# Performance work log

Hardware: AMD Instinct MI355X
Metric: run time of the kernel (lower is better)

## Reference

```python
"""Hybrid decoder trunk: DEPTH layers with parallel head groups (Hymba-style).

Each layer: RMSNorm -> ONE combined input projection whose columns are split into
  [diff-attention q | k | v | RG-LRU x-branch | RG-LRU gate-branch]
  head group A: causal differential attention (4 heads, partial rotary on first 1/4 of head dims)
  head group B: Griffin recurrent block (width-4 causal depthwise conv -> RG-LRU scan, times GeLU gate)
  group outputs concatenated -> ONE output projection -> residual add.
Then RMSNorm -> squared-ReLU MLP -> residual add, then a Gemma-3n style per-layer
input embedding: sigmoid(gate(RMSNorm(h))) * (p[l] @ W) added to the residual.
Final RMSNorm.

Inputs: x (BATCH, SEQ, D_MODEL) f32, p (DEPTH, BATCH, SEQ, 256) f32,
positions (BATCH, SEQ) int32, stacked per-layer weights with leading DEPTH axis.
Output: (BATCH, SEQ, D_MODEL).
"""
import math
import jax, jax.numpy as jnp
from jax import lax

D_MODEL = 1024
BATCH = 16
SEQ = 2048
DEPTH = 4

ATTN_WIDTH = D_MODEL // 2
RNN_WIDTH = D_MODEL - ATTN_WIDTH
DIFF_HEAD_DIM = 64
N_DIFF_HEADS = ATTN_WIDTH // (2 * DIFF_HEAD_DIM)
V_HEAD_DIM = 2 * DIFF_HEAD_DIM
ROT_DIM = DIFF_HEAD_DIM // 4
ROPE_THETA = 500000.0
LRU_BLOCK = 64
N_LRU_BLOCKS = RNN_WIDTH // LRU_BLOCK
CONV_WIDTH = 4
LRU_C = 8.0
D_FF = 4 * D_MODEL
PLE_DIM = 256
Q_BLOCK = 128
EPS = 1e-6
IN_WIDTH = 3 * ATTN_WIDTH + 2 * RNN_WIDTH


def rms_norm(x, g):
    xf = x.astype(jnp.float32)
    y = xf * lax.rsqrt(jnp.mean(xf * xf, axis=-1, keepdims=True) + EPS)
    return (y * g.astype(jnp.float32)).astype(x.dtype)


def partial_rope(x, positions):
    half = ROT_DIM // 2
    inv_freq = ROPE_THETA ** (-jnp.arange(half, dtype=jnp.float32) * 2.0 / ROT_DIM)
    ang = positions.astype(jnp.float32)[..., None] * inv_freq
    cos = jnp.cos(ang)[:, :, None, None, :]
    sin = jnp.sin(ang)[:, :, None, None, :]
    xr = x[..., :ROT_DIM].astype(jnp.float32)
    x1, x2 = xr[..., :half], xr[..., half:]
    rot = jnp.concatenate([x1 * cos - x2 * sin, x2 * cos + x1 * sin], axis=-1)
    return jnp.concatenate([rot.astype(x.dtype), x[..., ROT_DIM:]], axis=-1)


def diff_attention(q, k, v, lam):
    B, S = q.shape[0], q.shape[1]
    nb = S // Q_BLOCK
    scale = DIFF_HEAD_DIM ** -0.5
    qb = q.reshape(B, nb, Q_BLOCK, N_DIFF_HEADS, 2, DIFF_HEAD_DIM).transpose(1, 0, 2, 3, 4, 5)
    q_idx = jnp.arange(S).reshape(nb, Q_BLOCK)
    k_idx = jnp.arange(S)

    def block(args):
        q_blk, qi = args
        s = jnp.einsum('bqhcd,bkhcd->bhcqk', q_blk, k).astype(jnp.float32) * scale
        mask = qi[:, None] >= k_idx[None, :]
        s = jnp.where(mask, s, -jnp.inf)
        pr = jax.nn.softmax(s, axis=-1)
        attn = pr[:, :, 0] - lam * pr[:, :, 1]
        return jnp.einsum('bhqk,bkhe->bqhe', attn.astype(v.dtype), v)

    out = lax.map(block, (qb, q_idx))
    return out.transpose(1, 0, 2, 3, 4).reshape(B, S, N_DIFF_HEADS, V_HEAD_DIM)


def causal_depthwise_conv(x, w, b):
    y = lax.conv_general_dilated(
        x, w[:, None, :].astype(x.dtype), window_strides=(1,),
        padding=[(CONV_WIDTH - 1, 0)],
        dimension_numbers=('NWC', 'WIO', 'NWC'),
        feature_group_count=x.shape[-1])
    return y + b


def rg_lru(x, w_a, b_a, w_x, b_x, lam_param):
    B, S, _ = x.shape
    xb = x.reshape(B, S, N_LRU_BLOCKS, LRU_BLOCK)
    r = jax.nn.sigmoid((jnp.einsum('bsgi,gij->bsgj', xb, w_a).reshape(B, S, RNN_WIDTH) + b_a).astype(jnp.float32))
    i = jax.nn.sigmoid((jnp.einsum('bsgi,gij->bsgj', xb, w_x).reshape(B, S, RNN_WIDTH) + b_x).astype(jnp.float32))
    log_a = -LRU_C * r * jax.nn.softplus(-lam_param.astype(jnp.float32))
    a = jnp.exp(log_a)
    b = jnp.sqrt(-jnp.expm1(2.0 * log_a)) * (i * x.astype(jnp.float32))

    def combine(left, right):
        a_l, b_l = left
        a_r, b_r = right
        return a_l * a_r, a_r * b_l + b_r

    _, h = lax.associative_scan(combine, (a, b), axis=1)
    return h.astype(x.dtype)


def setup_inputs(seed: int = 0) -> dict:
    key = jax.random.key(seed)
    ks = jax.random.split(key, 24)
    f32 = jnp.float32
    nrm = lambda k, shape, s: jax.random.normal(k, shape, f32) * s
    gain = lambda k, shape: 1.0 + 0.05 * jax.random.normal(k, shape, f32)
    a0 = jax.random.uniform(ks[15], (DEPTH, RNN_WIDTH), f32, 0.9, 0.999)
    s0 = a0 ** (1.0 / LRU_C)
    lru_lambda = jnp.log(s0) - jnp.log1p(-s0)
    positions = jnp.broadcast_to(jnp.arange(SEQ, dtype=jnp.int32)[None, :], (BATCH, SEQ))
    return {
        'x': nrm(ks[0], (BATCH, SEQ, D_MODEL), 1.0),
        'p': nrm(ks[1], (DEPTH, BATCH, SEQ, PLE_DIM), 1.0),
        'positions': positions,
        'w_in': nrm(ks[2], (DEPTH, D_MODEL, IN_WIDTH), D_MODEL ** -0.5),
        'w_out': nrm(ks[3], (DEPTH, D_MODEL, D_MODEL), D_MODEL ** -0.5),
        'g_mix': gain(ks[4], (DEPTH, D_MODEL)),
        'g_subln': gain(ks[5], (DEPTH, V_HEAD_DIM)),
        'lam_q': nrm(ks[6], (DEPTH, 2, DIFF_HEAD_DIM), 0.1),
        'lam_k': nrm(ks[7], (DEPTH, 2, DIFF_HEAD_DIM), 0.1),
        'conv_w': nrm(ks[8], (DEPTH, CONV_WIDTH, RNN_WIDTH), CONV_WIDTH ** -0.5),
        'conv_b': nrm(ks[9], (DEPTH, RNN_WIDTH), 0.01),
        'w_gate_a': nrm(ks[10], (DEPTH, N_LRU_BLOCKS, LRU_BLOCK, LRU_BLOCK), LRU_BLOCK ** -0.5),
        'b_gate_a': nrm(ks[11], (DEPTH, RNN_WIDTH), 0.01),
        'w_gate_x': nrm(ks[12], (DEPTH, N_LRU_BLOCKS, LRU_BLOCK, LRU_BLOCK), LRU_BLOCK ** -0.5),
        'b_gate_x': nrm(ks[13], (DEPTH, RNN_WIDTH), 0.01),
        'lru_lambda': lru_lambda,
        'g_mlp': gain(ks[14], (DEPTH, D_MODEL)),
        'w_mlp_in': nrm(ks[16], (DEPTH, D_MODEL, D_FF), D_MODEL ** -0.5),
        'w_mlp_out': nrm(ks[17], (DEPTH, D_FF, D_MODEL), D_FF ** -0.5),
        'g_ple': gain(ks[18], (DEPTH, D_MODEL)),
        'w_ple_gate': nrm(ks[19], (DEPTH, D_MODEL, D_MODEL), D_MODEL ** -0.5),
        'w_ple_proj': nrm(ks[20], (DEPTH, PLE_DIM, D_MODEL), PLE_DIM ** -0.5),
        'g_final': gain(ks[21], (D_MODEL,)),
    }


def reference(x, p, positions, w_in, w_out, g_mix, g_subln, lam_q, lam_k, conv_w, conv_b,
              w_gate_a, b_gate_a, w_gate_x, b_gate_x, lru_lambda, g_mlp, w_mlp_in, w_mlp_out,
              g_ple, w_ple_gate, w_ple_proj, g_final):
    B, S, _ = x.shape
    h = x
    A, R = ATTN_WIDTH, RNN_WIDTH
    for l in range(DEPTH):
        hn = rms_norm(h, g_mix[l])
        proj = hn @ w_in[l]
        q, k, v, xr, gr = jnp.split(proj, [A, 2 * A, 3 * A, 3 * A + R], axis=-1)
        q = partial_rope(q.reshape(B, S, N_DIFF_HEADS, 2, DIFF_HEAD_DIM), positions)
        k = partial_rope(k.reshape(B, S, N_DIFF_HEADS, 2, DIFF_HEAD_DIM), positions)
        v = v.reshape(B, S, N_DIFF_HEADS, V_HEAD_DIM)
        lam_init = 0.8 - 0.6 * math.exp(-0.3 * l)
        dots = jnp.sum(lam_q[l].astype(jnp.float32) * lam_k[l].astype(jnp.float32), axis=-1)
        lam = jnp.exp(dots[0]) - jnp.exp(dots[1]) + lam_init
        o = diff_attention(q, k, v, lam)
        o = (rms_norm(o, g_subln[l]) * (1.0 - lam_init)).reshape(B, S, A)
        xc = causal_depthwise_conv(xr, conv_w[l], conv_b[l])
        y = rg_lru(xc, w_gate_a[l], b_gate_a[l], w_gate_x[l], b_gate_x[l], lru_lambda[l])
        y = y * jax.nn.gelu(gr)
        h = h + jnp.concatenate([o, y], axis=-1) @ w_out[l]
        hm = rms_norm(h, g_mlp[l])
        h = h + jnp.square(jax.nn.relu(hm @ w_mlp_in[l])) @ w_mlp_out[l]
        gate = jax.nn.sigmoid(rms_norm(h, g_ple[l]) @ w_ple_gate[l])
        h = h + gate * (p[l] @ w_ple_proj[l])
    return rms_norm(h, g_final)
```

## Files before the change

### kernel.hip

```cpp
#include <hip/hip_runtime.h>
#include <cstdio>
#include <cstdint>
__device__ __forceinline__ int tid_opaque() { int t = threadIdx.x; asm volatile("" : "+v"(t)); return t; }
namespace pg8 {
#define PG8_LAS __attribute__((address_space(3)))
typedef unsigned short bf16_t;
typedef short bf16x8 __attribute__((ext_vector_type(8)));
typedef float f32x4 __attribute__((ext_vector_type(4)));
typedef unsigned u32x4 __attribute__((ext_vector_type(4)));
constexpr int BM = 256, BK = 64, HALF = 128, HTB = HALF * BK * 2  , STAGE_BYTES = 8 * HTB, NXCD = 8, WGM = 8;

__host__ __device__ __forceinline__ int lds_byte(int r, int c) { const int st = (r >> 4) * 2 + (c >> 5), rr = r & 15, cc = c & 31, ob = rr * 64 + cc * 2; return st * 1024 + (ob ^ (((ob >> 9) & 1) << 5)); }
__host__ __device__ __forceinline__ void stage_rc(int b, int& R, int& C) { const int st = b / 1024, sb = b % 1024, swz = sb ^ (((sb >> 9) & 1) << 5); R = (st >> 1) * 16 + swz / 64; C = (st & 1) * 32 + (swz % 64) / 2; }
__host__ __device__ __forceinline__ int perm32(int rho) { const int n = rho >> 4, i = rho & 15; return 8 * (i >> 2) + 4 * n + (i & 3); }

struct Unit { int pm, pn; };
struct Gemm { const bf16_t* A; const bf16_t* Bt; int M, N, K; };

struct StaticOrder {
    int nM, nN, nwg, G, c;
    __host__ __device__ void init(int M, int N, int G_, int c_) { nM = M / BM; nN = N / BM; nwg = nM * nN; G = G_; c = c_; }
    __host__ __device__ bool next(int i, Unit& u) const {
        const long L = (long)i * G + c; if (L >= nwg) return false;
        int wgid = (int)L; { const int q = nwg / NXCD, r = nwg % NXCD, xcd = wgid % NXCD, off = wgid / NXCD; wgid = (xcd < r ? xcd * (q + 1) : r * (q + 1) + (xcd - r) * q) + off; }
// ... 481 lines not shown
  #pragma unroll
  for(int r=0;r<16;++r)rli[r]=__builtin_amdgcn_rcpf(wsf[32+crow(r,hi)]);
  bf16*Ow=Oh+(long)(q0+wid*QBLK)*PO;
  { bf16*stg=(bf16*)(shm+LDS_OST)+wid*2048;
    #pragma unroll
    for(int r=0;r<16;++r){const int orow=crow(r,hi);
      #pragma unroll
      for(int d0=0;d0<2;++d0)stg[orow*64+d0*32+r32]=__float2bfloat16(o[d0][r]*rli[r]);}
    asm volatile("s_waitcnt lgkmcnt(0)":::"memory");
    #pragma unroll
    for(int i=0;i<4;++i){const int row=i*8+(lane>>3),ch=lane&7; const u32x4 v=*(const u32x4*)(stg+row*64+ch*8); ATTN_STORE16(Ow+(long)row*PO+ch*8,v);} }
  asm volatile("s_waitcnt lgkmcnt(0)\n\ts_barrier":::"memory");
  #undef DMA_K
  #undef DMA_V
  #undef CMASK
  #undef START
  #undef RESC
  #undef ROT
}
constexpr int ATTN_LDS_BYTES=LDS_BYTES;
#undef SBAR
#undef WAIT_BAR
}
#include <hip/hip_cooperative_groups.h>
namespace cg = cooperative_groups;
constexpr int NWAVES = 8;
constexpr int BATCH = 16, SEQ = 2048, D = 1024, DEPTH = 4, FF = 4096, PLE = 256, INW = 2560, AW = 512, RW = 512;
constexpr int M = BATCH * SEQ;
constexpr size_t MiB = 1u << 20;
constexpr size_t WS_CS = 1 * MiB;
constexpr size_t WS_SSQ0 = 3 * MiB, WS_SSQ1 = 5 * MiB;
constexpr size_t WS_W = 8 * MiB, W_LAYER = 25 * MiB + 512 * 1024;
constexpr size_t WO_IN = 0, WO_OUT = 5 * MiB, WO_W1 = 7 * MiB, WO_W2 = 15 * MiB, WO_PG = 23 * MiB, WO_PP = 25 * MiB;
constexpr size_t WS_P16 = 110 * MiB;
constexpr size_t WS_XB0 = 126 * MiB;
constexpr size_t WS_R = 190 * MiB;
constexpr size_t WS_PROJ = WS_R;
constexpr size_t WS_OV = WS_R + 160 * MiB;
constexpr size_t WS_AO = WS_R + 224 * MiB;
constexpr size_t WS_HB = WS_R;
constexpr size_t WS_PP = WS_R;
constexpr size_t WS_END = WS_R + 288 * MiB;
static_assert(WS_W + DEPTH * W_LAYER <= WS_P16 && WS_P16 + (size_t)M * PLE * 2 <= WS_XB0 && WS_XB0 + (size_t)M * D * 2 <= WS_R && WS_HB + (size_t)M * FF * 2 <= WS_END, "d_ws map");
constexpr int RING_BYTES = 131072;
constexpr int LDS_BYTES = 147456;

#define GAS __attribute__((address_space(1)))
#define LAS __attribute__((address_space(3)))
typedef unsigned short bf16;
typedef unsigned v4u __attribute__((ext_vector_type(4)));
typedef float f32x4 __attribute__((ext_vector_type(4)));
typedef short bf16x8 __attribute__((ext_vector_type(8)));
#define LDS_WAIT() asm volatile("s_waitcnt lgkmcnt(0)" ::: "memory")
#define VM_WAIT() asm volatile("s_waitcnt vmcnt(0)" ::: "memory")
__device__ __forceinline__ unsigned f2bf(float f) { unsigned u = __builtin_bit_cast(unsigned, f); return (u + 0x7fffu + ((u >> 16) & 1u)) >> 16; }
__device__ __forceinline__ unsigned pk2(float lo, float hi) { unsigned r; asm("v_cvt_pk_bf16_f32 %0, %1, %2" : "=v"(r) : "v"(lo), "v"(hi)); return r; }
__device__ __forceinline__ float bf2f(unsigned short v) { return __uint_as_float((unsigned)v << 16); }
__device__ __forceinline__ float sigmoid_f(float x) { return __builtin_amdgcn_rcpf(1.f + __builtin_amdgcn_exp2f(-1.4426950408889634f * x)); }

typedef GAS unsigned gu32;
#define RLX_AGENT __ATOMIC_RELAXED, __HIP_MEMORY_SCOPE_AGENT
#define XB_TMO      128
#define XB_XCNT(j)  (256  + 64 * (j))
#define XB_XSUB(j)  (1280 + 64 * (j))
#define XB_XGEN(j)  (2304 + 64 * (j))
#define XB_TOP      3328
#define XB_TOPGEN   3392
#define XCD_BAR_WORDS 3456
#define XB_SPIN_CAP (1u << 18)

__device__ __forceinline__ unsigned xb_ld(unsigned* p)              { return __hip_atomic_load(p, __ATOMIC_RELAXED, __HIP_MEMORY_SCOPE_AGENT); }
__device__ __forceinline__ unsigned xb_add(unsigned* p, unsigned v) { return __hip_atomic_fetch_add(p, v, __ATOMIC_RELAXED, __HIP_MEMORY_SCOPE_AGENT); }
__device__ __forceinline__ unsigned xb_xcc_id() { return (unsigned)__builtin_amdgcn_s_getreg((3 << 11) | 20) & 0xFu; }
#define XB_SPIN(cond, bar) do { unsigned _sp = 0; while (cond) { __builtin_amdgcn_s_sleep(1); \
    if ((++_sp & 255u) == 0u) { if (xb_ld(&(bar)[XB_TMO])) break; if (_sp > XB_SPIN_CAP) { atomicAdd(&(bar)[XB_TMO], 1u); break; } } } } while (0)

struct XcdBarrier {
    unsigned* bar; unsigned x;
    volatile LAS unsigned* st;
};

__device__ __forceinline__ XcdBarrier xcd_barrier_post(unsigned* bar, volatile LAS unsigned* st) {
    XcdBarrier b; b.bar = bar; b.x = xb_xcc_id(); b.st = st;
    if (threadIdx.x == 0) (void)xb_add(&bar[XB_XCNT(b.x)], 1u);
    return b;
}
__device__ __forceinline__ void xcd_barrier_complete(unsigned* bar, unsigned x, unsigned& nloc, unsigned& nx) {
    const unsigned G = gridDim.x * gridDim.y * gridDim.z;
    unsigned sum, cnt, mine, sp = 0u;
    for (;;) {
        sum = 0u; cnt = 0u; mine = 0u;
#pragma unroll
        for (unsigned j = 0; j < 16; ++j) { const unsigned c = xb_ld(&bar[XB_XCNT(j)]); sum += c; cnt += (c > 0u) ? 1u : 0u; mine = (j == x) ? c : mine; }
        if (sum == G) break;
        __builtin_amdgcn_s_sleep(1);
        if ((++sp & 255u) == 0u) { if (xb_ld(&bar[XB_TMO])) break; if (sp > XB_SPIN_CAP) { atomicAdd(&bar[XB_TMO], 1u); break; } }
    }
    nloc = mine > 0u ? mine : 1u; nx = cnt > 0u ? cnt : 1u;
}

__device__ __forceinline__ void xcd_barrier(const XcdBarrier& b) {
    asm volatile("s_waitcnt vmcnt(0)" ::: "memory");
    __syncthreads();
    if (threadIdx.x == 0) {
        unsigned* bar = b.bar;
        __builtin_amdgcn_s_waitcnt(0);
        unsigned nloc = b.st[0], nx = b.st[1];
        if (nloc == 0u) { xcd_barrier_complete(bar, b.x, nloc, nx); b.st[0] = nloc; b.st[1] = nx; }
        const unsigned old = xb_add(&bar[XB_XSUB(b.x)], 1u);
        const unsigned gen = old / nloc;
        if (old + 1u == (gen + 1u) * nloc) {
            __builtin_amdgcn_fence(__ATOMIC_RELEASE, "agent");
            asm volatile("s_waitcnt vmcnt(0)" ::: "memory");
            const unsigned og = xb_add(&bar[XB_TOP], 1u);
            const unsigned tg = og / nx;
            if (og + 1u == (tg + 1u) * nx) xb_add(&bar[XB_TOPGEN], 1u);
            else XB_SPIN(xb_ld(&bar[XB_TOPGEN]) == tg, bar);
            __builtin_amdgcn_fence(__ATOMIC_ACQUIRE, "agent");
            xb_add(&bar[XB_XGEN(b.x)], 1u);
            asm volatile("s_waitcnt vmcnt(0)" ::: "memory");
        } else {
            XB_SPIN(xb_ld(&bar[XB_XGEN(b.x)]) == gen, bar);
            __builtin_amdgcn_fence(__ATOMIC_ACQUIRE, "agent");
            asm volatile("s_waitcnt vmcnt(0)" ::: "memory");
        }
    }
    __syncthreads();
}

struct Frame {
    LAS unsigned char* lds;
    LAS const unsigned long long* tab;
};
struct Who { int tid, lane, wave, vcu, G; };
__device__ __forceinline__ Who who() { Who w; w.tid = tid_opaque(); w.lane = w.tid & 63; w.wave = __builtin_amdgcn_readfirstlane(w.tid >> 6);
    int bx = blockIdx.x, G = gridDim.x; asm volatile("" : "+s"(bx), "+s"(G)); w.G = G; w.vcu = (G % 8 == 0) ? (bx % 8) * (G / 8) + bx / 8 : bx; return w; }
__device__ __forceinline__ int opaque_s(int v) { asm volatile("" : "+s"(v)); return v; }
__device__ __forceinline__ const void* ptab(LAS const unsigned long long* tab, int k) {
    const unsigned long long v = tab[k]; const unsigned lo = __builtin_amdgcn_readfirstlane((unsigned)v), hi = __builtin_amdgcn_readfirstlane((unsigned)(v >> 32));
    return (const void*)(((unsigned long long)hi << 32) | lo);
}
#define FIN(k) ((const float*)ptab(F.tab, (k)))
#define FOUT() ((float*)ptab(F.tab, 23))
#define FWS(off) ((unsigned char*)ptab(F.tab, 24) + (off))
enum { I_X = 0, I_P, I_POS, I_WIN, I_WOUT, I_GMIX, I_GSUBLN, I_LAMQ, I_LAMK, I_CONVW, I_CONVB, I_WGA, I_BGA, I_WGX, I_BGX, I_LRULAM, I_GMLP, I_WMLPIN, I_WMLPOUT, I_GPLE, I_WPLEGATE, I_WPLEPROJ, I_GFINAL };

__device__ __forceinline__ float wave_sum(float v) {
#pragma unroll
    for (int o = 1; o < 64; o <<= 1) v += __shfl_xor(v, o);
    return v;
}
__device__ __forceinline__ void p0_transpose_item(const float* W, const float* gain, int K, int N, bf16* WT, LAS float* scr, int item, int lane) {
    const int nblk = N / 32, kb = item / nblk, nb = item % nblk, k0 = 64 * kb, n0 = 32 * nb;
#pragma unroll 8
    for (int i = 0; i < 32; ++i) { const int kk = 2 * i + (lane >> 5); const float gk = gain ? gain[k0 + kk] : 1.f; scr[kk * 33 + (lane & 31)] = W[(size_t)(k0 + kk) * N + n0 + (lane & 31)] * gk; }
    LDS_WAIT(); asm volatile("" ::: "memory");
    const int c = lane & 7;
#pragma unroll
    for (int j = 0; j < 4; ++j) { const int n = (lane >> 3) + 8 * j; const LAS float* s = scr + (8 * c) * 33 + n;
        v4u o; o.x = pk2(s[0 * 33], s[1 * 33]); o.y = pk2(s[2 * 33], s[3 * 33]); o.z = pk2(s[4 * 33], s[5 * 33]); o.w = pk2(s[6 * 33], s[7 * 33]);
        *(GAS v4u*)(WT + (size_t)(n0 + n) * K + k0 + 8 * c) = o; }
    LDS_WAIT(); asm volatile("" ::: "memory");
}
__device__ __forceinline__ void p0_prologue(Frame& F) {
    const Who W = who();
    LAS float* scr = (LAS float*)(F.lds + W.wave * 16384);
    const int gw = W.vcu * NWAVES + W.wave, NGW = W.G * NWAVES;
    unsigned char* ws = FWS(0);
    const float *w_in = FIN(I_WIN), *w_out = FIN(I_WOUT), *w_mlp_in = FIN(I_WMLPIN), *w_mlp_out = FIN(I_WMLPOUT), *w_ple_gate = FIN(I_WPLEGATE), *w_ple_proj = FIN(I_WPLEPROJ), *g_mix = FIN(I_GMIX), *g_mlp = FIN(I_GMLP), *g_ple = FIN(I_GPLE);
    constexpr int I_IN = (D / 64) * (INW / 32), I_OUT = (D / 64) * (D / 32), I_1 = (D / 64) * (FF / 32), I_2 = (FF / 64) * (D / 32), I_PG = I_OUT, I_PP = (PLE / 64) * (D / 32);
    constexpr int PER_L = I_IN + I_OUT + I_1 + I_2 + I_PG + I_PP;
    for (int it = gw; it < DEPTH * PER_L; it += NGW) {
        const int l = it / PER_L; int r = it % PER_L; bf16* wl = (bf16*)(ws + WS_W + (size_t)l * W_LAYER);
        if (r < I_IN) { p0_transpose_item(w_in + (size_t)l * D * INW, g_mix + l * D, D, INW, (bf16*)((unsigned char*)wl + WO_IN), scr, r, W.lane); continue; } r -= I_IN;
        if (r < I_OUT) { p0_transpose_item(w_out + (size_t)l * D * D, nullptr, D, D, (bf16*)((unsigned char*)wl + WO_OUT), scr, r, W.lane); continue; } r -= I_OUT;
        if (r < I_1) { p0_transpose_item(w_mlp_in + (size_t)l * D * FF, g_mlp + l * D, D, FF, (bf16*)((unsigned char*)wl + WO_W1), scr, r, W.lane); continue; } r -= I_1;
        if (r < I_2) { p0_transpose_item(w_mlp_out + (size_t)l * FF * D, nullptr, FF, D, (bf16*)((unsigned char*)wl + WO_W2), scr, r, W.lane); continue; } r -= I_2;
        if (r < I_PG) { p0_transpose_item(w_ple_gate + (size_t)l * D * D, g_ple + l * D, D, D, (bf16*)((unsigned char*)wl + WO_PG), scr, r, W.lane); continue; } r -= I_PG;
        p0_transpose_item(w_ple_proj + (size_t)l * PLE * D, nullptr, PLE, D, (bf16*)((unsigned char*)wl + WO_PP), scr, r, W.lane);
    }
    const float* x_ = FIN(I_X); float* H_ = FOUT(); bf16* XB1_ = (bf16*)(ws + WS_OV); float* SSQ1_ = (float*)(ws + WS_SSQ1); float* CS_ = (float*)(ws + WS_CS); const int* pos_ = (const int*)FIN(I_POS);
#pragma unroll 2
    for (int m = gw; m < M; m += NGW) {
        const GAS f32x4* xr = (const GAS f32x4*)(x_ + (size_t)m * D) + W.lane;
        GAS unsigned long long* o8 = (GAS unsigned long long*)(XB1_ + (size_t)m * D) + W.lane; float s = 0.f;
#pragma unroll
        for (int j = 0; j < 4; ++j) { const f32x4 v = xr[64 * j]; s += (v.x * v.x + v.y * v.y) + (v.z * v.z + v.w * v.w);
            o8[64 * j] = (unsigned long long)pk2(v.x, v.y) | ((unsigned long long)pk2(v.z, v.w) << 32); }
        s = wave_sum(s);
        if (W.lane < 16) SSQ1_[(size_t)m * 16 + W.lane] = (W.lane == 0) ? s : 0.f;
    }
}
__device__ __forceinline__ void convert_p(Frame& F, int l) {
    const Who W = who();
    const float* src = FIN(I_P) + (size_t)l * M * PLE; bf16* P16_ = (bf16*)FWS(WS_P16);
#pragma unroll 4
    for (size_t e = (size_t)W.vcu * NWAVES * 64 + W.tid; e < (size_t)M * PLE / 8; e += (size_t)W.G * NWAVES * 64) {
        const f32x4 a = *(const GAS f32x4*)(src + e * 8), b = *(const GAS f32x4*)(src + e * 8 + 4);
        v4u o; o.x = pk2(a.x, a.y); o.y = pk2(a.z, a.w); o.z = pk2(b.x, b.y); o.w = pk2(b.z, b.w);
        *(GAS v4u*)(P16_ + e * 8) = o; }
}
__device__ __forceinline__ void final_norm(Frame& F) {
    const Who W = who();
    const int gw = W.vcu * NWAVES + W.wave, NGW = W.G * NWAVES;
    const float* SSQ1_ = (const float*)FWS(WS_SSQ1); float* H_ = FOUT(); const float* gf_ = FIN(I_GFINAL);
    for (int m = gw; m < M; m += NGW) {
        const float rs = pg8::row_rs(SSQ1_, m);
        GAS f32x4* hr = (GAS f32x4*)(H_ + (size_t)m * D) + W.lane; const GAS f32x4* gr = (const GAS f32x4*)gf_ + W.lane;
#pragma unroll
        for (int j = 0; j < 4; ++j) { const f32x4 v = hr[64 * j], g = gr[64 * j]; hr[64 * j] = v * rs * g; }
    }
}

__device__ __forceinline__ void lru_item(Frame& F, int l, int item) {
    const int b = item >> 4, g = (item >> 1) & 7, hf = item & 1;
    const int tid_ = tid_opaque(), lane = tid_ & 63, w = __builtin_amdgcn_readfirstlane(tid_ >> 6), r = lane & 15, q = lane >> 4;
    LAS float* xcs = (LAS float*)(F.lds + w * 4352);
    LAS float* car = (LAS float*)(F.lds + 36864);
    const bf16* pj = (const bf16*)FWS(WS_PROJ) + (size_t)b * SEQ * INW;
    bf16* ao = (bf16*)FWS(WS_AO) + (size_t)b * SEQ * D;
    const int cch = g * 64 + lane;
    const float* conv_w = FIN(I_CONVW);
    const float cw0 = conv_w[(l * 4 + 0) * RW + cch], cw1 = conv_w[(l * 4 + 1) * RW + cch], cw2 = conv_w[(l * 4 + 2) * RW + cch], cw3 = conv_w[(l * 4 + 3) * RW + cch], cb = FIN(I_CONVB)[l * RW + cch];
    bf16x8 Bf[2][2][2];
#pragma unroll
    for (int gate = 0; gate < 2; ++gate) { const float* W = (gate ? FIN(I_WGX) : FIN(I_WGA)) + (size_t)(l * 8 + g) * 64 * 64;
#pragma unroll
        for (int n = 0; n < 2; ++n)
#pragma unroll
            for (int kk = 0; kk < 2; ++kk) { const float* wp = W + (size_t)(32 * kk + 8 * q) * 64 + hf * 32 + 16 * n + r; v4u pw;
                pw.x = pk2(wp[0 * 64], wp[1 * 64]); pw.y = pk2(wp[2 * 64], wp[3 * 64]); pw.z = pk2(wp[4 * 64], wp[5 * 64]); pw.w = pk2(wp[6 * 64], wp[7 * 64]);
                Bf[gate][n][kk] = __builtin_bit_cast(bf16x8, pw); } }
    float ba[2], bx[2], sp8[2];
#pragma unroll
    for (int n = 0; n < 2; ++n) { const int ch = l * RW + g * 64 + hf * 32 + 16 * n + r; ba[n] = FIN(I_BGA)[ch]; bx[n] = FIN(I_BGX)[ch];
        const float z = -FIN(I_LRULAM)[ch]; sp8[n] = 8.f * (fmaxf(z, 0.f) + log1pf(__expf(-fabsf(z)))); }
    float hin[2] = {0.f, 0.f};
    const int t0 = w * 256;
    const bf16* xcol = pj + 3 * AW + cch;
    const bf16* gcol = pj + 3 * AW + RW + g * 64 + hf * 32 + r;
    bf16* ycol = ao + AW + g * 64 + hf * 32 + r;
#pragma unroll 1
    for (int pass = 0; pass < 2; ++pass) {
        float h3 = 0.f, h2 = 0.f, h1 = 0.f;
        if (t0 != 0) { h3 = bf2f(xcol[(size_t)(t0 - 3) * INW]); h2 = bf2f(xcol[(size_t)(t0 - 2) * INW]); h1 = bf2f(xcol[(size_t)(t0 - 1) * INW]); }
        float hrun[2] = {pass ? hin[0] : 0.f, pass ? hin[1] : 0.f}, Arun[2] = {1.f, 1.f};
        unsigned short xq[16];
#pragma unroll
        for (int tt = 0; tt < 16; ++tt) xq[tt] = xcol[(size_t)(t0 + tt) * INW];
#pragma unroll 1
        for (int sc = 0; sc < 16; ++sc) {
            const int ts = t0 + sc * 16, tn = (sc < 15) ? ts + 16 : ts;
            unsigned short xn[16];
#pragma unroll
            for (int tt = 0; tt < 16; ++tt) xn[tt] = xcol[(size_t)(tn + tt) * INW];
            unsigned short gq[2][4];
            if (pass) {
#pragma unroll
                for (int n = 0; n < 2; ++n)
#pragma unroll
                    for (int i = 0; i < 4; ++i) gq[n][i] = gcol[(size_t)(ts + 4 * q + i) * INW + 16 * n];
            } else {
#pragma unroll
                for (int n = 0; n < 2; ++n)
#pragma unroll
                    for (int i = 0; i < 4; ++i) gq[n][i] = 0;
            }
#pragma unroll
            for (int tt = 0; tt < 16; ++tt) { const float xv = bf2f(xq[tt]); const float xc = cb + cw0 * h3 + cw1 * h2 + cw2 * h1 + cw3 * xv; h3 = h2; h2 = h1; h1 = xv; xcs[tt * 68 + lane] = xc; }
            asm volatile("s_waitcnt lgkmcnt(0)" ::: "memory");
            bf16x8 Af[2];
#pragma unroll
            for (int kk = 0; kk < 2; ++kk) { const LAS f32x4* ap = (const LAS f32x4*)(xcs + r * 68 + 32 * kk + 8 * q); const f32x4 a0 = ap[0], a1 = ap[1];
                v4u pw; pw.x = pk2(a0.x, a0.y); pw.y = pk2(a0.z, a0.w); pw.z = pk2(a1.x, a1.y); pw.w = pk2(a1.z, a1.w); Af[kk] = __builtin_bit_cast(bf16x8, pw); }
            f32x4 Da[2], Dx[2];
#pragma unroll
            for (int n = 0; n < 2; ++n) { Da[n] = (f32x4){0.f, 0.f, 0.f, 0.f}; Dx[n] = Da[n];
#pragma unroll
                for (int kk = 0; kk < 2; ++kk) { Da[n] = __builtin_amdgcn_mfma_f32_16x16x32_bf16(Af[kk], Bf[0][n][kk], Da[n], 0, 0, 0); Dx[n] = __builtin_amdgcn_mfma_f32_16x16x32_bf16(Af[kk], Bf[1][n][kk], Dx[n], 0, 0, 0); } }
#pragma unroll
            for (int n = 0; n < 2; ++n) {
                float a[4], bb[4];
#pragma unroll
                for (int i = 0; i < 4; ++i) { const float xcv = xcs[(4 * q + i) * 68 + hf * 32 + 16 * n + r];
                    const float ra = sigmoid_f(Da[n][i] + ba[n]), ix = sigmoid_f(Dx[n][i] + bx[n]);
                    const float la = -ra * sp8[n]; const float av = __builtin_amdgcn_exp2f(1.4426950408889634f * la);
                    const float y2 = 2.f * la;
                    const float ser = -y2 * (1.f + y2 * (0.5f + y2 * (0.16666667f + y2 * (0.041666668f + y2 * 0.008333334f))));
                    const float em = (y2 > -0.25f) ? ser : (1.f - av * av);
                    a[i] = av; bb[i] = __builtin_amdgcn_sqrtf(fmaxf(em, 0.f)) * (ix * xcv); }
                const float Al = (a[0] * a[1]) * (a[2] * a[3]);
                const float Hl = ((bb[0] * a[1] + bb[1]) * a[2] + bb[2]) * a[3] + bb[3];
                const float A0 = __shfl(Al, r), A1 = __shfl(Al, r + 16), A2 = __shfl(Al, r + 32), A3 = __shfl(Al, r + 48);
                const float H0 = __shfl(Hl, r), H1 = __shfl(Hl, r + 16), H2 = __shfl(Hl, r + 32), H3 = __shfl(Hl, r + 48);
                const float c0 = hrun[n], c1 = A0 * c0 + H0, c2 = A1 * c1 + H1, c3 = A2 * c2 + H2, c4 = A3 * c3 + H3;
                hrun[n] = c4; Arun[n] *= (A0 * A1) * (A2 * A3);
                if (pass) { float h = (q == 0) ? c0 : (q == 1) ? c1 : (q == 2) ? c2 : c3;
#pragma unroll
                    for (int i = 0; i < 4; ++i) { h = a[i] * h + bb[i]; const float gv = bf2f(gq[n][i]);
                        const float ge = gv * sigmoid_f(1.5957691216057308f * (gv + 0.044715f * gv * gv * gv));
                        ycol[(size_t)(ts + 4 * q + i) * D + 16 * n] = (bf16)(pk2(h * ge, 0.f) & 0xffffu); } }
            }
#pragma unroll
            for (int tt = 0; tt < 16; ++tt) xq[tt] = xn[tt];
        }
        if (pass == 0) {
            if (q == 0) {
#pragma unroll
                for (int n = 0; n < 2; ++n) { car[w * 64 + n * 16 + r] = Arun[n]; car[w * 64 + 32 + n * 16 + r] = hrun[n]; } }
            __syncthreads();
#pragma unroll
            for (int n = 0; n < 2; ++n) { float h = 0.f; for (int w2 = 0; w2 < w; ++w2) h = car[w2 * 64 + n * 16 + r] * h + car[w2 * 64 + 32 + n * 16 + r]; hin[n] = h; }
        }
    }
    __syncthreads();
}

__device__ __forceinline__ void attn_post(Frame& F, int l, int b, int h, int qb, float lam, float oscale) {
    const int tid_ = tid_opaque(), lane = tid_ & 63, wave_ = __builtin_amdgcn_readfirstlane(tid_ >> 6), rsub = lane >> 4, e8 = (lane & 15) * 8;
    const float* gs = FIN(I_GSUBLN) + l * 128 + e8; const bf16* OV_ = (const bf16*)FWS(WS_OV); bf16* AO_ = (bf16*)FWS(WS_AO); const f32x4 g0 = *(const f32x4*)gs, g1 = *(const f32x4*)(gs + 4);
    const size_t rowbase = (size_t)b * SEQ + qb * 256 + wave_ * 32;
#pragma unroll 4
    for (int it = 0; it < 8; ++it) { const size_t row = rowbase + it * 4 + rsub;
        const v4u a = *(const GAS v4u*)(OV_ + row * D + h * 256 + e8), c = *(const GAS v4u*)(OV_ + row * D + h * 256 + 128 + e8);
        f32x4 d0 = {pg8::bf_lo(a.x) - lam * pg8::bf_lo(c.x), pg8::bf_hi(a.x) - lam * pg8::bf_hi(c.x), pg8::bf_lo(a.y) - lam * pg8::bf_lo(c.y), pg8::bf_hi(a.y) - lam * pg8::bf_hi(c.y)};
        f32x4 d1 = {pg8::bf_lo(a.z) - lam * pg8::bf_lo(c.z), pg8::bf_hi(a.z) - lam * pg8::bf_hi(c.z), pg8::bf_lo(a.w) - lam * pg8::bf_lo(c.w), pg8::bf_hi(a.w) - lam * pg8::bf_hi(c.w)};
        float ss = pg8::sumsq8(d0, d1);
        ss += __shfl_xor(ss, 1); ss += __shfl_xor(ss, 2); ss += __shfl_xor(ss, 4); ss += __shfl_xor(ss, 8);
        const float rs = __builtin_amdgcn_rsqf(ss * (1.f / 128.f) + 1e-6f) * oscale;
        d0 = d0 * rs * g0; d1 = d1 * rs * g1;
        v4u o; o.x = pk2(d0.x, d0.y); o.y = pk2(d0.z, d0.w); o.z = pk2(d1.x, d1.y); o.w = pk2(d1.z, d1.w);
        *(GAS v4u*)(AO_ + row * D + h * 128 + e8) = o; }
}

struct Args { const void* in[23]; float* out; unsigned char* ws; int ph_lo, ph_hi; };
constexpr int N_PHASES = 2 + 6 * DEPTH;
__global__ void __launch_bounds__(NWAVES * 64, 2) hymba_fwd(Args args) {
    extern __shared__ __attribute__((aligned(16))) unsigned char lds[];
    cg::grid_group grid = cg::this_grid();
    Frame F;
    F.lds = (LAS unsigned char*)lds;
    { LAS unsigned long long* tabw = (LAS unsigned long long*)(F.lds + RING_BYTES + 1024);
      if (threadIdx.x == 0) {
#pragma unroll
          for (int k = 0; k < 23; ++k) tabw[k] = (unsigned long long)args.in[k];
          tabw[23] = (unsigned long long)args.out; tabw[24] = (unsigned long long)args.ws; }
      F.tab = tabw; }
    __syncthreads();
    const int lo = args.ph_lo, hi = args.ph_hi;
#define IN(k) (lo <= (k) && (k) < hi)
#define SEAM(k) do { if (IN(k) && IN((k) + 1)) xcd_barrier(bar); } while (0)

    if (blockIdx.x == 0) { unsigned* bw = (unsigned*)args.ws; for (int u = threadIdx.x; u < XCD_BAR_WORDS; u += NWAVES * 64) bw[u] = 0u; }
    if (threadIdx.x < 2) ((volatile LAS unsigned*)(F.lds + RING_BYTES + 2048))[threadIdx.x] = 0u;
    if (IN(0)) { p0_prologue(F); }
    grid.sync();
    XcdBarrier bar = xcd_barrier_post((unsigned*)args.ws, (volatile LAS unsigned*)(F.lds + RING_BYTES + 2048));

#pragma unroll 1
    for (int l_ = 0; l_ < DEPTH; ++l_) {
        const int pb = 1 + 6 * l_;
        if (IN(pb + 0)) {
            const Who W = who(); const int l = opaque_s(l_);
            unsigned char* ws = FWS(0); const unsigned char* wl = ws + WS_W + (size_t)l * W_LAYER;
            pg8::Gemm g{(const bf16*)(ws + WS_OV), (const bf16*)(wl + WO_IN), M, INW, D}; pg8::StaticOrder S; S.init(M, INW, W.G, opaque_s((int)blockIdx.x));
            pg8::EpiIn E{(bf16*)(ws + WS_PROJ), INW, (const float*)(ws + WS_SSQ1), (const int*)FIN(I_POS), attn_body::C2};
            pg8::gemm_phase<pg8::EpiIn, pg8::StaticOrder, true, true>(F.lds, g, S, E);
        }
        SEAM(pb + 0);
        if (IN(pb + 1)) {
            const Who W = who(); const int l = opaque_s(l_);
            float lam, oscale;
            { const float* lq = FIN(I_LAMQ) + l * 128; const float* lk = FIN(I_LAMK) + l * 128;
              const float d0 = wave_sum(lq[W.lane] * lk[W.lane]), d1 = wave_sum(lq[64 + W.lane] * lk[64 + W.lane]);
              const float li = 0.8f - 0.6f * __expf(-0.3f * (float)l); lam = __expf(d0) - __expf(d1) + li; oscale = 1.f - li; }
#if defined(PROBE_ATTN2)
            for (int rep_ = 0; rep_ < 2; ++rep_)
#endif
            for (int item = W.vcu; item < 256; item += W.G) {
                const int bh = item >> 2, s = item & 3, b = bh >> 2, h = bh & 3;
                const attn_body::bf16* pj = (const attn_body::bf16*)((const bf16*)FWS(WS_PROJ) + (size_t)b * SEQ * INW); attn_body::bf16* ov = (attn_body::bf16*)((bf16*)FWS(WS_OV) + (size_t)b * SEQ * D);
#pragma unroll 1
                for (int k = 0; k < 2; ++k) { const int qb = k ? 7 - s : s;
#pragma unroll 1
                    for (int j = 0; j < 4; ++j) { const int c = j >> 1, vh = j & 1;
                        attn_body::attn_unit<8>(qb, pj + (h * 2 + c) * 64, pj + AW + (h * 2 + c) * 64, pj + 2 * AW + h * 128 + vh * 64, ov + h * 256 + c * 128 + vh * 64, (char*)lds); }
                    VM_WAIT(); __syncthreads(); __builtin_amdgcn_fence(__ATOMIC_ACQUIRE, "agent"); VM_WAIT();
                    attn_post(F, l, b, h, qb, lam, oscale);
                }
            }
            __syncthreads();
#if defined(PROBE_LRU2)
            for (int rep_ = 0; rep_ < 2; ++rep_)
#endif
            for (int item = W.vcu; item < 256; item += W.G) lru_item(F, l, item);
        }
        SEAM(pb + 1);
        if (IN(pb + 2)) {
            const Who W = who(); const int l = opaque_s(l_);
            unsigned char* ws = FWS(0); const unsigned char* wl = ws + WS_W + (size_t)l * W_LAYER;
            pg8::Gemm g{(const bf16*)(ws + WS_AO), (const bf16*)(wl + WO_OUT), M, D, D}; pg8::StaticOrder S; S.init(M, D, W.G, opaque_s((int)blockIdx.x));
            float* Hp = FOUT(); pg8::EpiRes E{l == 0 ? FIN(I_X) : (const float*)Hp, Hp, (bf16*)(ws + WS_XB0), (float*)(ws + WS_SSQ0)};
            pg8::gemm_phase<pg8::EpiRes, pg8::StaticOrder, true, true>(F.lds, g, S, E);
        }
        SEAM(pb + 2);
        if (IN(pb + 3)) {
            const Who W = who(); const int l = opaque_s(l_);
            convert_p(F, l);
            unsigned char* ws = FWS(0); const unsigned char* wl = ws + WS_W + (size_t)l * W_LAYER;
            pg8::Gemm g{(const bf16*)(ws + WS_XB0), (const bf16*)(wl + WO_W1), M, FF, D}; pg8::StaticOrder S; S.init(M, FF, W.G, opaque_s((int)blockIdx.x));
            pg8::EpiMlpIn E{(bf16*)(ws + WS_HB), FF, (const float*)(ws + WS_SSQ0)};
            pg8::gemm_phase<pg8::EpiMlpIn, pg8::StaticOrder, true, true>(F.lds, g, S, E);
        }
        SEAM(pb + 3);
        if (IN(pb + 4)) {
            const Who W = who(); const int l = opaque_s(l_);
            unsigned char* ws = FWS(0); const unsigned char* wl = ws + WS_W + (size_t)l * W_LAYER;
            pg8::Gemm g{(const bf16*)(ws + WS_HB), (const bf16*)(wl + WO_W2), M, D, FF}; pg8::StaticOrder S; S.init(M, D, W.G, opaque_s((int)blockIdx.x));
            float* Hp = FOUT(); pg8::EpiRes E{Hp, Hp, (bf16*)(ws + WS_XB0), (float*)(ws + WS_SSQ0)};
            pg8::gemm_phase<pg8::EpiRes, pg8::StaticOrder, true, true>(F.lds, g, S, E);
        }
        SEAM(pb + 4);
        if (IN(pb + 5)) {
            const Who W = who(); const int l = opaque_s(l_);
            { unsigned char* ws = FWS(0); const unsigned char* wl = ws + WS_W + (size_t)l * W_LAYER;
              pg8::Gemm g{(const bf16*)(ws + WS_P16), (const bf16*)(wl + WO_PP), M, D, opaque_s(PLE)}; pg8::StaticOrder S; S.init(M, D, W.G, opaque_s((int)blockIdx.x));
              pg8::EpiPlain E{(bf16*)(ws + WS_PP), D};
              pg8::gemm_phase<pg8::EpiPlain, pg8::StaticOrder, true, true>(F.lds, g, S, E); }
            VM_WAIT(); __syncthreads();
            { unsigned char* ws = FWS(0); const unsigned char* wl = ws + WS_W + (size_t)l * W_LAYER;
              pg8::Gemm g{(const bf16*)(ws + WS_XB0), (const bf16*)(wl + WO_PG), M, D, D}; pg8::StaticOrder S; S.init(M, D, W.G, opaque_s((int)blockIdx.x));
              pg8::EpiPle E{FOUT(), (bf16*)(ws + WS_OV), (const float*)(ws + WS_SSQ0), (float*)(ws + WS_SSQ1), (const bf16*)(ws + WS_PP)};
              pg8::gemm_phase<pg8::EpiPle, pg8::StaticOrder, true, true>(F.lds, g, S, E); }
        }
        SEAM(pb + 5);
    }
    if (IN(N_PHASES - 1)) final_norm(F);
#undef IN
#undef SEAM
}

extern "C" void kernel_launch(void* const* d_in, const int* in_sizes, int n_in, void* d_out, int out_size, void* d_ws, size_t ws_size, hipStream_t stream) {
    static int grid = 0;
    if (grid == 0) {
        if (n_in != 23 || in_sizes[0] != M * D || out_size != M * D || ws_size < WS_END) { fprintf(stderr, "kernel_launch: unexpected shapes: n_in %d in0 %d out %d ws %zu (need %zu); nothing launched\n", n_in, n_in > 0 ? in_sizes[0] : -1, out_size, ws_size, (size_t)WS_END); grid = -1; return; }
        int dev = 0, cus = 0, per_cu = 0;
        if (hipGetDevice(&dev) != hipSuccess || hipDeviceGetAttribute(&cus, hipDeviceAttributeMultiprocessorCount, dev) != hipSuccess) { grid = -1; return; }
        if (hipFuncSetAttribute((const void*)hymba_fwd, hipFuncAttributeMaxDynamicSharedMemorySize, LDS_BYTES) != hipSuccess) { fprintf(stderr, "kernel_launch: hipFuncSetAttribute failed\n"); grid = -1; return; }
        if (hipOccupancyMaxActiveBlocksPerMultiprocessor(&per_cu, (const void*)hymba_fwd, NWAVES * 64, LDS_BYTES) != hipSuccess || per_cu < 1) { fprintf(stderr, "kernel_launch: occupancy query reports %d\n", per_cu); per_cu = 1; }
        (void)hipGetLastError();
        grid = cus * per_cu;
    }
    if (grid < 0) return;
    Args a{};
    for (int i = 0; i < 23; ++i) a.in[i] = d_in[i];
    a.out = (float*)d_out; a.ws = (unsigned char*)d_ws;
#ifndef MK_CUTS
    a.ph_lo = 0; a.ph_hi = N_PHASES;
    void* kargs[] = {&a};
    hipError_t e = hipLaunchCooperativeKernel((const void*)hymba_fwd, dim3(grid), dim3(NWAVES * 64), kargs, LDS_BYTES, stream);
    if (e != hipSuccess) fprintf(stderr, "kernel_launch: cooperative launch failed: %s (grid %d)\n", hipGetErrorString(e), grid);
#else
    for (int ph = 0; ph < N_PHASES; ++ph) { a.ph_lo = ph; a.ph_hi = ph + 1; void* kargs[] = {&a};
        hipError_t e = hipLaunchCooperativeKernel((const void*)hymba_fwd, dim3(grid), dim3(NWAVES * 64), kargs, LDS_BYTES, stream);
        if (e != hipSuccess) { fprintf(stderr, "kernel_launch: launch %d failed: %s\n", ph, hipGetErrorString(e)); break; } }
// ... 3 lines not shown
```

Measured before the change: 6.003 ms.

## Cache RG-LRU gate coefficients in workspace to avoid recomputing the first pass

The RG-LRU scan used to run two full passes, each redoing the causal conv, the gate MFMAs and the transcendentals. Now the first pass stores the per-timestep decay log and input term, packed as bf16 pairs, into a workspace buffer. The second pass reloads them and only does the carry-in scan and the gated output. This trades recomputation for extra global memory traffic, and rounding the coefficients to bf16 adds precision loss in the recurrence. The weight-transpose prologue is also changed: loads are batched into registers and the gain multiply is applied after the LDS transpose with vector loads, and a few unroll pragmas are raised.

```diff
diff --git a/kernel.hip b/kernel.hip
--- a/kernel.hip
+++ b/kernel.hip
@@ -657,13 +657,18 @@
 }
 __device__ __forceinline__ void p0_transpose_item(const float* W, const float* gain, int K, int N, bf16* WT, LAS float* scr, int item, int lane) {
     const int nblk = N / 32, kb = item / nblk, nb = item % nblk, k0 = 64 * kb, n0 = 32 * nb;
-#pragma unroll 8
-    for (int i = 0; i < 32; ++i) { const int kk = 2 * i + (lane >> 5); const float gk = gain ? gain[k0 + kk] : 1.f; scr[kk * 33 + (lane & 31)] = W[(size_t)(k0 + kk) * N + n0 + (lane & 31)] * gk; }
+    const int c = lane & 7;
+    float v[32];
+#pragma unroll
+    for (int i = 0; i < 32; ++i) v[i] = W[(size_t)(k0 + 2 * i + (lane >> 5)) * N + n0 + (lane & 31)];
+    f32x4 ga = {1.f, 1.f, 1.f, 1.f}, gb = ga;
+    if (gain) { ga = *(const f32x4*)(gain + k0 + 8 * c); gb = *(const f32x4*)(gain + k0 + 8 * c + 4); }
+#pragma unroll
+    for (int i = 0; i < 32; ++i) scr[(2 * i + (lane >> 5)) * 33 + (lane & 31)] = v[i];
     LDS_WAIT(); asm volatile("" ::: "memory");
-    const int c = lane & 7;
 #pragma unroll
     for (int j = 0; j < 4; ++j) { const int n = (lane >> 3) + 8 * j; const LAS float* s = scr + (8 * c) * 33 + n;
-        v4u o; o.x = pk2(s[0 * 33], s[1 * 33]); o.y = pk2(s[2 * 33], s[3 * 33]); o.z = pk2(s[4 * 33], s[5 * 33]); o.w = pk2(s[6 * 33], s[7 * 33]);
+        v4u o; o.x = pk2(s[0 * 33] * ga.x, s[1 * 33] * ga.y); o.y = pk2(s[2 * 33] * ga.z, s[3 * 33] * ga.w); o.z = pk2(s[4 * 33] * gb.x, s[5 * 33] * gb.y); o.w = pk2(s[6 * 33] * gb.z, s[7 * 33] * gb.w);
         *(GAS v4u*)(WT + (size_t)(n0 + n) * K + k0 + 8 * c) = o; }
     LDS_WAIT(); asm volatile("" ::: "memory");
 }
@@ -685,7 +690,7 @@
         p0_transpose_item(w_ple_proj + (size_t)l * PLE * D, nullptr, PLE, D, (bf16*)((unsigned char*)wl + WO_PP), scr, r, W.lane);
     }
     const float* x_ = FIN(I_X); float* H_ = FOUT(); bf16* XB1_ = (bf16*)(ws + WS_OV); float* SSQ1_ = (float*)(ws + WS_SSQ1); float* CS_ = (float*)(ws + WS_CS); const int* pos_ = (const int*)FIN(I_POS);
-#pragma unroll 2
+#pragma unroll 4
     for (int m = gw; m < M; m += NGW) {
         const GAS f32x4* xr = (const GAS f32x4*)(x_ + (size_t)m * D) + W.lane;
         GAS unsigned long long* o8 = (GAS unsigned long long*)(XB1_ + (size_t)m * D) + W.lane; float s = 0.f;
@@ -709,6 +714,7 @@
     const Who W = who();
     const int gw = W.vcu * NWAVES + W.wave, NGW = W.G * NWAVES;
     const float* SSQ1_ = (const float*)FWS(WS_SSQ1); float* H_ = FOUT(); const float* gf_ = FIN(I_GFINAL);
+#pragma unroll 4
     for (int m = gw; m < M; m += NGW) {
         const float rs = pg8::row_rs(SSQ1_, m);
         GAS f32x4* hr = (GAS f32x4*)(H_ + (size_t)m * D) + W.lane; const GAS f32x4* gr = (const GAS f32x4*)gf_ + W.lane;
@@ -724,32 +730,32 @@
     LAS float* car = (LAS float*)(F.lds + 36864);
     const bf16* pj = (const bf16*)FWS(WS_PROJ) + (size_t)b * SEQ * INW;
     bf16* ao = (bf16*)FWS(WS_AO) + (size_t)b * SEQ * D;
-    const int cch = g * 64 + lane;
-    const float* conv_w = FIN(I_CONVW);
-    const float cw0 = conv_w[(l * 4 + 0) * RW + cch], cw1 = conv_w[(l * 4 + 1) * RW + cch], cw2 = conv_w[(l * 4 + 2) * RW + cch], cw3 = conv_w[(l * 4 + 3) * RW + cch], cb = FIN(I_CONVB)[l * RW + cch];
-    bf16x8 Bf[2][2][2];
-#pragma unroll
-    for (int gate = 0; gate < 2; ++gate) { const float* W = (gate ? FIN(I_WGX) : FIN(I_WGA)) + (size_t)(l * 8 + g) * 64 * 64;
-#pragma unroll
-        for (int n = 0; n < 2; ++n)
-#pragma unroll
-            for (int kk = 0; kk < 2; ++kk) { const float* wp = W + (size_t)(32 * kk + 8 * q) * 64 + hf * 32 + 16 * n + r; v4u pw;
-                pw.x = pk2(wp[0 * 64], wp[1 * 64]); pw.y = pk2(wp[2 * 64], wp[3 * 64]); pw.z = pk2(wp[4 * 64], wp[5 * 64]); pw.w = pk2(wp[6 * 64], wp[7 * 64]);
-                Bf[gate][n][kk] = __builtin_bit_cast(bf16x8, pw); } }
-    float ba[2], bx[2], sp8[2];
-#pragma unroll
-    for (int n = 0; n < 2; ++n) { const int ch = l * RW + g * 64 + hf * 32 + 16 * n + r; ba[n] = FIN(I_BGA)[ch]; bx[n] = FIN(I_BGX)[ch];
-        const float z = -FIN(I_LRULAM)[ch]; sp8[n] = 8.f * (fmaxf(z, 0.f) + log1pf(__expf(-fabsf(z)))); }
-    float hin[2] = {0.f, 0.f};
+    v4u* lb = (v4u*)FWS(WS_XB0) + ((size_t)item * NWAVES + w) * (16 * 2 * 64) + lane;
     const int t0 = w * 256;
-    const bf16* xcol = pj + 3 * AW + cch;
     const bf16* gcol = pj + 3 * AW + RW + g * 64 + hf * 32 + r;
     bf16* ycol = ao + AW + g * 64 + hf * 32 + r;
-#pragma unroll 1
-    for (int pass = 0; pass < 2; ++pass) {
+    float hin[2] = {0.f, 0.f};
+    {
+        const int cch = g * 64 + lane;
+        const float* conv_w = FIN(I_CONVW);
+        const float cw0 = conv_w[(l * 4 + 0) * RW + cch], cw1 = conv_w[(l * 4 + 1) * RW + cch], cw2 = conv_w[(l * 4 + 2) * RW + cch], cw3 = conv_w[(l * 4 + 3) * RW + cch], cb = FIN(I_CONVB)[l * RW + cch];
+        bf16x8 Bf[2][2][2];
+#pragma unroll
+        for (int gate = 0; gate < 2; ++gate) { const float* W = (gate ? FIN(I_WGX) : FIN(I_WGA)) + (size_t)(l * 8 + g) * 64 * 64;
+#pragma unroll
+            for (int n = 0; n < 2; ++n)
+#pragma unroll
+                for (int kk = 0; kk < 2; ++kk) { const float* wp = W + (size_t)(32 * kk + 8 * q) * 64 + hf * 32 + 16 * n + r; v4u pw;
+                    pw.x = pk2(wp[0 * 64], wp[1 * 64]); pw.y = pk2(wp[2 * 64], wp[3 * 64]); pw.z = pk2(wp[4 * 64], wp[5 * 64]); pw.w = pk2(wp[6 * 64], wp[7 * 64]);
+                    Bf[gate][n][kk] = __builtin_bit_cast(bf16x8, pw); } }
+        float ba[2], bx[2], sp8[2];
+#pragma unroll
+        for (int n = 0; n < 2; ++n) { const int ch = l * RW + g * 64 + hf * 32 + 16 * n + r; ba[n] = FIN(I_BGA)[ch]; bx[n] = FIN(I_BGX)[ch];
+            const float z = -FIN(I_LRULAM)[ch]; sp8[n] = 8.f * (fmaxf(z, 0.f) + log1pf(__expf(-fabsf(z)))); }
+        const bf16* xcol = pj + 3 * AW + cch;
         float h3 = 0.f, h2 = 0.f, h1 = 0.f;
         if (t0 != 0) { h3 = bf2f(xcol[(size_t)(t0 - 3) * INW]); h2 = bf2f(xcol[(size_t)(t0 - 2) * INW]); h1 = bf2f(xcol[(size_t)(t0 - 1) * INW]); }
-        float hrun[2] = {pass ? hin[0] : 0.f, pass ? hin[1] : 0.f}, Arun[2] = {1.f, 1.f};
+        float hrun[2] = {0.f, 0.f}, Arun[2] = {1.f, 1.f};
         unsigned short xq[16];
 #pragma unroll
         for (int tt = 0; tt < 16; ++tt) xq[tt] = xcol[(size_t)(t0 + tt) * INW];
@@ -759,18 +765,6 @@
             unsigned short xn[16];
 #pragma unroll
             for (int tt = 0; tt < 16; ++tt) xn[tt] = xcol[(size_t)(tn + tt) * INW];
-            unsigned short gq[2][4];
-            if (pass) {
-#pragma unroll
-                for (int n = 0; n < 2; ++n)
-#pragma unroll
-                    for (int i = 0; i < 4; ++i) gq[n][i] = gcol[(size_t)(ts + 4 * q + i) * INW + 16 * n];
-            } else {
-#pragma unroll
-                for (int n = 0; n < 2; ++n)
-#pragma unroll
-                    for (int i = 0; i < 4; ++i) gq[n][i] = 0;
-            }
 #pragma unroll
             for (int tt = 0; tt < 16; ++tt) { const float xv = bf2f(xq[tt]); const float xc = cb + cw0 * h3 + cw1 * h2 + cw2 * h1 + cw3 * xv; h3 = h2; h2 = h1; h1 = xv; xcs[tt * 68 + lane] = xc; }
             asm volatile("s_waitcnt lgkmcnt(0)" ::: "memory");
@@ -785,37 +779,67 @@
                 for (int kk = 0; kk < 2; ++kk) { Da[n] = __builtin_amdgcn_mfma_f32_16x16x32_bf16(Af[kk], Bf[0][n][kk], Da[n], 0, 0, 0); Dx[n] = __builtin_amdgcn_mfma_f32_16x16x32_bf16(Af[kk], Bf[1][n][kk], Dx[n], 0, 0, 0); } }
 #pragma unroll
             for (int n = 0; n < 2; ++n) {
-                float a[4], bb[4];
+                float a[4], bb[4]; v4u st;
 #pragma unroll
                 for (int i = 0; i < 4; ++i) { const float xcv = xcs[(4 * q + i) * 68 + hf * 32 + 16 * n + r];
                     const float ra = sigmoid_f(Da[n][i] + ba[n]), ix = sigmoid_f(Dx[n][i] + bx[n]);
-                    const float la = -ra * sp8[n]; const float av = __builtin_amdgcn_exp2f(1.4426950408889634f * la);
+                    const float la = -ra * sp8[n];
                     const float y2 = 2.f * la;
                     const float ser = -y2 * (1.f + y2 * (0.5f + y2 * (0.16666667f + y2 * (0.041666668f + y2 * 0.008333334f))));
-                    const float em = (y2 > -0.25f) ? ser : (1.f - av * av);
-                    a[i] = av; bb[i] = __builtin_amdgcn_sqrtf(fmaxf(em, 0.f)) * (ix * xcv); }
+                    const float a2 = __builtin_amdgcn_exp2f(1.4426950408889634f * y2);
+                    const float em = (y2 > -0.25f) ? ser : (1.f - a2);
+                    const float bv = __builtin_amdgcn_sqrtf(fmaxf(em, 0.f)) * (ix * xcv);
+                    const unsigned pr = pk2(la * 1.4426950408889634f, bv); st[i] = pr;
+                    a[i] = __builtin_amdgcn_exp2f(bf2f((unsigned short)(pr & 0xffffu))); bb[i] = __uint_as_float(pr & 0xffff0000u); }
+                lb[(sc * 2 + n) * 64] = st;
                 const float Al = (a[0] * a[1]) * (a[2] * a[3]);
                 const float Hl = ((bb[0] * a[1] + bb[1]) * a[2] + bb[2]) * a[3] + bb[3];
                 const float A0 = __shfl(Al, r), A1 = __shfl(Al, r + 16), A2 = __shfl(Al, r + 32), A3 = __shfl(Al, r + 48);
                 const float H0 = __shfl(Hl, r), H1 = __shfl(Hl, r + 16), H2 = __shfl(Hl, r + 32), H3 = __shfl(Hl, r + 48);
                 const float c0 = hrun[n], c1 = A0 * c0 + H0, c2 = A1 * c1 + H1, c3 = A2 * c2 + H2, c4 = A3 * c3 + H3;
                 hrun[n] = c4; Arun[n] *= (A0 * A1) * (A2 * A3);
-                if (pass) { float h = (q == 0) ? c0 : (q == 1) ? c1 : (q == 2) ? c2 : c3;
-#pragma unroll
-                    for (int i = 0; i < 4; ++i) { h = a[i] * h + bb[i]; const float gv = bf2f(gq[n][i]);
-                        const float ge = gv * sigmoid_f(1.5957691216057308f * (gv + 0.044715f * gv * gv * gv));
-                        ycol[(size_t)(ts + 4 * q + i) * D + 16 * n] = (bf16)(pk2(h * ge, 0.f) & 0xffffu); } }
             }
 #pragma unroll
             for (int tt = 0; tt < 16; ++tt) xq[tt] = xn[tt];
         }
-        if (pass == 0) {
-            if (q == 0) {
-#pragma unroll
-                for (int n = 0; n < 2; ++n) { car[w * 64 + n * 16 + r] = Arun[n]; car[w * 64 + 32 + n * 16 + r] = hrun[n]; } }
-            __syncthreads();
-#pragma unroll
-            for (int n = 0; n < 2; ++n) { float h = 0.f; for (int w2 = 0; w2 < w; ++w2) h = car[w2 * 64 + n * 16 + r] * h + car[w2 * 64 + 32 + n * 16 + r]; hin[n] = h; }
+        if (q == 0) {
+#pragma unroll
+            for (int n = 0; n < 2; ++n) { car[w * 64 + n * 16 + r] = Arun[n]; car[w * 64 + 32 + n * 16 + r] = hrun[n]; } }
+        __syncthreads();
+#pragma unroll
+        for (int n = 0; n < 2; ++n) { float h = 0.f; for (int w2 = 0; w2 < w; ++w2) h = car[w2 * 64 + n * 16 + r] * h + car[w2 * 64 + 32 + n * 16 + r]; hin[n] = h; }
+    }
+    {
+        VM_WAIT();
+        float hrun[2] = {hin[0], hin[1]};
+        v4u cur[2]; cur[0] = lb[0]; cur[1] = lb[64];
+#pragma unroll 1
+        for (int sc = 0; sc < 16; ++sc) {
+            const int ts = t0 + sc * 16, scn = (sc < 15) ? sc + 1 : sc;
+            v4u nxt[2]; nxt[0] = lb[(scn * 2 + 0) * 64]; nxt[1] = lb[(scn * 2 + 1) * 64];
+            unsigned short gq[2][4];
+#pragma unroll
+            for (int n = 0; n < 2; ++n)
+#pragma unroll
+                for (int i = 0; i < 4; ++i) gq[n][i] = gcol[(size_t)(ts + 4 * q + i) * INW + 16 * n];
+#pragma unroll
+            for (int n = 0; n < 2; ++n) {
+                float a[4], bb[4];
+#pragma unroll
+                for (int i = 0; i < 4; ++i) { const unsigned pr = cur[n][i]; a[i] = __builtin_amdgcn_exp2f(__uint_as_float(pr << 16)); bb[i] = __uint_as_float(pr & 0xffff0000u); }
+                const float Al = (a[0] * a[1]) * (a[2] * a[3]);
+                const float Hl = ((bb[0] * a[1] + bb[1]) * a[2] + bb[2]) * a[3] + bb[3];
+                const float A0 = __shfl(Al, r), A1 = __shfl(Al, r + 16), A2 = __shfl(Al, r + 32);
+                const float H0 = __shfl(Hl, r), H1 = __shfl(Hl, r + 16), H2 = __shfl(Hl, r + 32), H3 = __shfl(Hl, r + 48), A3 = __shfl(Al, r + 48);
+                const float c0 = hrun[n], c1 = A0 * c0 + H0, c2 = A1 * c1 + H1, c3 = A2 * c2 + H2, c4 = A3 * c3 + H3;
+                hrun[n] = c4;
+                float h = (q == 0) ? c0 : (q == 1) ? c1 : (q == 2) ? c2 : c3;
+#pragma unroll
+                for (int i = 0; i < 4; ++i) { h = a[i] * h + bb[i]; const float gv = bf2f(gq[n][i]);
+                    const float ge = gv * sigmoid_f(1.5957691216057308f * (gv + 0.044715f * gv * gv * gv));
+                    ycol[(size_t)(ts + 4 * q + i) * D + 16 * n] = (bf16)(pk2(h * ge, 0.f) & 0xffffu); }
+            }
+            cur[0] = nxt[0]; cur[1] = nxt[1];
         }
     }
     __syncthreads();
```

Result: faster. 5.859 ms (-2.4%).
